# Kernel tuning notes

Measured on AMD Instinct MI355X. Metric: run time of the kernel, lower is better.

The kernel has to match this reference:

```python
"""One inference step of a hybrid decoder trunk (Hymba-style parallel head groups: S5 diagonal SSM group + short gated convolution group) with macaron half-step SwiGLU FFNs, for two request groups sharing one set of weights.

Inputs:
  x_prompt      (BATCH, SEQ, D_MODEL)          new sequences, positions 0..SEQ-1
  x_sample      (DEC_BATCH, DEC_SEQ, D_MODEL)  new tokens at positions PAST_LEN..PAST_LEN+DEC_SEQ-1
  state_ssm_re  (DEPTH, DEC_BATCH, N_SSM_GROUPS, SSM_STATE)  real part of carried S5 state
  state_ssm_im  (DEPTH, DEC_BATCH, N_SSM_GROUPS, SSM_STATE)  imaginary part of carried S5 state
  state_conv    (DEPTH, DEC_BATCH, CONV_K-1, CONV_WIDTH)     last CONV_K-1 conv input rows
  followed by the per-layer weights (leading DEPTH axis) and final_norm (D_MODEL,).

Output tuple:
  (y_prompt (BATCH, SEQ, D_MODEL),
   y_sample (DEC_BATCH, DEC_SEQ, D_MODEL),
   new_ssm_re_prompt (DEPTH, BATCH, N_SSM_GROUPS, SSM_STATE),
   new_ssm_im_prompt (DEPTH, BATCH, N_SSM_GROUPS, SSM_STATE),
   new_conv_prompt   (DEPTH, BATCH, CONV_K-1, CONV_WIDTH),
   new_ssm_re_sample (DEPTH, DEC_BATCH, N_SSM_GROUPS, SSM_STATE),
   new_ssm_im_sample (DEPTH, DEC_BATCH, N_SSM_GROUPS, SSM_STATE),
   new_conv_sample   (DEPTH, DEC_BATCH, CONV_K-1, CONV_WIDTH))
"""
import math
import jax, jax.numpy as jnp
from jax import lax

D_MODEL = 1024
BATCH = 8
SEQ = 2048
DEPTH = 1
DEC_BATCH = 128
DEC_SEQ = 1

MIX_WIDTH = D_MODEL
SSM_WIDTH = MIX_WIDTH // 2
CONV_WIDTH = MIX_WIDTH - SSM_WIDTH
SSM_GROUP = 16
N_SSM_GROUPS = SSM_WIDTH // SSM_GROUP
SSM_STATE = 64
CONV_K = 3
D_FF = 2816
IN_PROJ_WIDTH = SSM_WIDTH + 3 * CONV_WIDTH
EPS = 1e-6
DT_MIN = 1e-3
DT_MAX = 1e-1


def rmsnorm(x, g):
    xf = x.astype(jnp.float32)
    r = lax.rsqrt(jnp.mean(xf * xf, axis=-1, keepdims=True) + EPS)
    return (xf * r * g.astype(jnp.float32)).astype(x.dtype)


def swiglu(x, w_gate, w_up, w_down):
    return (jax.nn.silu(x @ w_gate) * (x @ w_up)) @ w_down


def s5_discretize(lam_re, lam_im, log_dt, b_re, b_im):
    f32 = jnp.float32
    dt = jnp.exp(log_dt.astype(f32))[:, None]
    lr = lam_re.astype(f32)
    li = lam_im.astype(f32)
    mag = jnp.exp(lr * dt)
    ab_re = mag * jnp.cos(li * dt)
    ab_im = mag * jnp.sin(li * dt)
    den = lr * lr + li * li
    nr = ab_re - 1.0
    ni = ab_im
    coef_re = ((nr * lr + ni * li) / den)[..., None]
    coef_im = ((ni * lr - nr * li) / den)[..., None]
    br = b_re.astype(f32)
    bi = b_im.astype(f32)
    bb_re = coef_re * br - coef_im * bi
    bb_im = coef_re * bi + coef_im * br
    return ab_re, ab_im, bb_re, bb_im


def _complex_affine_combine(e1, e2):
    a1r, a1i, b1r, b1i = e1
    a2r, a2i, b2r, b2i = e2
    return (a1r * a2r - a1i * a2i,
            a1r * a2i + a1i * a2r,
            a2r * b1r - a2i * b1i + b2r,
            a2r * b1i + a2i * b1r + b2i)


def s5_mixer(u, h0_re, h0_im, lam_re, lam_im, log_dt, b_re, b_im, c_re, c_im, d_skip, w_glu, b_glu):
    f32 = jnp.float32
    bsz, seq_len, _ = u.shape
    uf = u.astype(f32)
    ug = uf.reshape(bsz, seq_len, N_SSM_GROUPS, SSM_GROUP)
    ab_re, ab_im, bb_re, bb_im = s5_discretize(lam_re, lam_im, log_dt, b_re, b_im)
    bu_re = jnp.einsum('blgc,gpc->blgp', ug, bb_re)
    bu_im = jnp.einsum('blgc,gpc->blgp', ug, bb_im)
    h0r = h0_re.astype(f32)
    h0i = h0_im.astype(f32)
    bu_re = bu_re.at[:, 0].add(ab_re * h0r - ab_im * h0i)
    bu_im = bu_im.at[:, 0].add(ab_re * h0i + ab_im * h0r)
    a_re = jnp.broadcast_to(ab_re, bu_re.shape)
    a_im = jnp.broadcast_to(ab_im, bu_im.shape)
    _, _, x_re, x_im = lax.associative_scan(_complex_affine_combine, (a_re, a_im, bu_re, bu_im), axis=1)
    y = (jnp.einsum('blgp,gcp->blgc', x_re, c_re.astype(f32))
         - jnp.einsum('blgp,gcp->blgc', x_im, c_im.astype(f32)))
    y = y.reshape(bsz, seq_len, SSM_WIDTH) + d_skip.astype(f32) * uf
    z = jax.nn.gelu(y)
    out = z * jax.nn.sigmoid(z @ w_glu.astype(f32) + b_glu.astype(f32))
    return out.astype(u.dtype), x_re[:, -1], x_im[:, -1]


def short_conv_mixer(x_in, gate_b, gate_c, buf, conv_w):
    seq_len = x_in.shape[1]
    v = gate_c * x_in
    vp = jnp.concatenate([buf.astype(v.dtype), v], axis=1)
    z = conv_w[0] * vp[:, 0:seq_len]
    for k in range(1, CONV_K):
        z = z + conv_w[k] * vp[:, k:k + seq_len]
    return gate_b * z, vp[:, -(CONV_K - 1):]


def decoder_layer(x, h_re, h_im, conv_buf,
                  ffn1_norm, ffn1_w_gate, ffn1_w_up, ffn1_w_down,
                  mix_norm, w_in,
                  ssm_lambda_re, ssm_lambda_im, ssm_log_dt, ssm_b_re, ssm_b_im,
                  ssm_c_re, ssm_c_im, ssm_d, ssm_w_glu, ssm_b_glu,
                  conv_w, w_out,
                  ffn2_norm, ffn2_w_gate, ffn2_w_up, ffn2_w_down):
    h = x + 0.5 * swiglu(rmsnorm(x, ffn1_norm), ffn1_w_gate, ffn1_w_up, ffn1_w_down)
    p = rmsnorm(h, mix_norm) @ w_in
    u = p[..., :SSM_WIDTH]
    x_conv = p[..., SSM_WIDTH:SSM_WIDTH + CONV_WIDTH]
    gate_b = p[..., SSM_WIDTH + CONV_WIDTH:SSM_WIDTH + 2 * CONV_WIDTH]
    gate_c = p[..., SSM_WIDTH + 2 * CONV_WIDTH:]
    s_out, new_re, new_im = s5_mixer(u, h_re, h_im, ssm_lambda_re, ssm_lambda_im, ssm_log_dt,
                                     ssm_b_re, ssm_b_im, ssm_c_re, ssm_c_im, ssm_d, ssm_w_glu, ssm_b_glu)
    c_out, new_buf = short_conv_mixer(x_conv, gate_b, gate_c, conv_buf, conv_w)
    h = h + jnp.concatenate([s_out, c_out.astype(s_out.dtype)], axis=-1) @ w_out
    h = h + 0.5 * swiglu(rmsnorm(h, ffn2_norm), ffn2_w_gate, ffn2_w_up, ffn2_w_down)
    return h, new_re, new_im, new_buf


def setup_inputs(seed: int = 0) -> dict:
    key = jax.random.key(seed)
    ks = jax.random.split(key, 40)
    f32 = jnp.float32

    def nrm(k, shape, scale):
        return scale * jax.random.normal(k, shape, f32)

    n_idx = jnp.arange(SSM_STATE, dtype=f32)
    gp = (DEPTH, N_SSM_GROUPS, SSM_STATE)
    return {
        "x_prompt": nrm(ks[0], (BATCH, SEQ, D_MODEL), 1.0),
        "x_sample": nrm(ks[1], (DEC_BATCH, DEC_SEQ, D_MODEL), 1.0),
        "state_ssm_re": nrm(ks[2], (DEPTH, DEC_BATCH, N_SSM_GROUPS, SSM_STATE), 0.1),
        "state_ssm_im": nrm(ks[3], (DEPTH, DEC_BATCH, N_SSM_GROUPS, SSM_STATE), 0.1),
        "state_conv": nrm(ks[4], (DEPTH, DEC_BATCH, CONV_K - 1, CONV_WIDTH), 1.0),
        "ffn1_norm": 1.0 + nrm(ks[5], (DEPTH, D_MODEL), 0.02),
        "ffn1_w_gate": nrm(ks[6], (DEPTH, D_MODEL, D_FF), D_MODEL ** -0.5),
        "ffn1_w_up": nrm(ks[7], (DEPTH, D_MODEL, D_FF), D_MODEL ** -0.5),
        "ffn1_w_down": nrm(ks[8], (DEPTH, D_FF, D_MODEL), D_FF ** -0.5),
        "mix_norm": 1.0 + nrm(ks[9], (DEPTH, D_MODEL), 0.02),
        "w_in": nrm(ks[10], (DEPTH, D_MODEL, IN_PROJ_WIDTH), D_MODEL ** -0.5),
        "ssm_lambda_re": -0.5 + nrm(ks[11], gp, 0.01),
        "ssm_lambda_im": math.pi * n_idx + nrm(ks[12], gp, 0.01),
        "ssm_log_dt": jax.random.uniform(ks[13], (DEPTH, N_SSM_GROUPS), f32,
                                         minval=math.log(DT_MIN), maxval=math.log(DT_MAX)),
        "ssm_b_re": nrm(ks[14], (DEPTH, N_SSM_GROUPS, SSM_STATE, SSM_GROUP), (2 * SSM_GROUP) ** -0.5),
        "ssm_b_im": nrm(ks[15], (DEPTH, N_SSM_GROUPS, SSM_STATE, SSM_GROUP), (2 * SSM_GROUP) ** -0.5),
        "ssm_c_re": nrm(ks[16], (DEPTH, N_SSM_GROUPS, SSM_GROUP, SSM_STATE), SSM_STATE ** -0.5),
        "ssm_c_im": nrm(ks[17], (DEPTH, N_SSM_GROUPS, SSM_GROUP, SSM_STATE), SSM_STATE ** -0.5),
        "ssm_d": nrm(ks[18], (DEPTH, SSM_WIDTH), 1.0),
        "ssm_w_glu": nrm(ks[19], (DEPTH, SSM_WIDTH, SSM_WIDTH), SSM_WIDTH ** -0.5),
        "ssm_b_glu": nrm(ks[20], (DEPTH, SSM_WIDTH), 0.02),
        "conv_w": nrm(ks[21], (DEPTH, CONV_K, CONV_WIDTH), CONV_K ** -0.5),
        "w_out": nrm(ks[22], (DEPTH, MIX_WIDTH, D_MODEL), MIX_WIDTH ** -0.5),
        "ffn2_norm": 1.0 + nrm(ks[23], (DEPTH, D_MODEL), 0.02),
        "ffn2_w_gate": nrm(ks[24], (DEPTH, D_MODEL, D_FF), D_MODEL ** -0.5),
        "ffn2_w_up": nrm(ks[25], (DEPTH, D_MODEL, D_FF), D_MODEL ** -0.5),
        "ffn2_w_down": nrm(ks[26], (DEPTH, D_FF, D_MODEL), D_FF ** -0.5),
        "final_norm": 1.0 + nrm(ks[27], (D_MODEL,), 0.02),
    }


def reference(x_prompt, x_sample, state_ssm_re, state_ssm_im, state_conv,
              ffn1_norm, ffn1_w_gate, ffn1_w_up, ffn1_w_down,
              mix_norm, w_in,
              ssm_lambda_re, ssm_lambda_im, ssm_log_dt, ssm_b_re, ssm_b_im,
              ssm_c_re, ssm_c_im, ssm_d, ssm_w_glu, ssm_b_glu,
              conv_w, w_out,
              ffn2_norm, ffn2_w_gate, ffn2_w_up, ffn2_w_down,
              final_norm):
    n_prompt = x_prompt.shape[0]
    hp = x_prompt
    hs = x_sample
    p_re, p_im, p_conv, s_re, s_im, s_conv = [], [], [], [], [], []
    for l in range(DEPTH):
        lw = (ffn1_norm[l], ffn1_w_gate[l], ffn1_w_up[l], ffn1_w_down[l],
              mix_norm[l], w_in[l],
              ssm_lambda_re[l], ssm_lambda_im[l], ssm_log_dt[l], ssm_b_re[l], ssm_b_im[l],
              ssm_c_re[l], ssm_c_im[l], ssm_d[l], ssm_w_glu[l], ssm_b_glu[l],
              conv_w[l], w_out[l],
              ffn2_norm[l], ffn2_w_gate[l], ffn2_w_up[l], ffn2_w_down[l])
        zero_h = jnp.zeros((n_prompt, N_SSM_GROUPS, SSM_STATE), jnp.float32)
        zero_buf = jnp.zeros((n_prompt, CONV_K - 1, CONV_WIDTH), x_prompt.dtype)
        hp, r_p, i_p, b_p = decoder_layer(hp, zero_h, zero_h, zero_buf, *lw)
        hs, r_s, i_s, b_s = decoder_layer(hs, state_ssm_re[l], state_ssm_im[l], state_conv[l], *lw)
        p_re.append(r_p); p_im.append(i_p); p_conv.append(b_p)
        s_re.append(r_s); s_im.append(i_s); s_conv.append(b_s)
    y_prompt = rmsnorm(hp, final_norm)
    y_sample = rmsnorm(hs, final_norm)
    new_ssm_re_prompt = jnp.stack(p_re, axis=0)
    new_ssm_im_prompt = jnp.stack(p_im, axis=0)
    new_conv_prompt = jnp.stack(p_conv, axis=0)
    new_ssm_re_sample = jnp.stack(s_re, axis=0)
    new_ssm_im_sample = jnp.stack(s_im, axis=0)
    new_conv_sample = jnp.stack(s_conv, axis=0)
    return (y_prompt, y_sample, new_ssm_re_prompt, new_ssm_im_prompt, new_conv_prompt,
            new_ssm_re_sample, new_ssm_im_sample, new_conv_sample)
```

## Files before the change

kernel.hip:

```cpp
#include <hip/hip_runtime.h>
#include <hip/hip_cooperative_groups.h>
#include <cstdio>
#include <cstdint>
namespace cg = cooperative_groups;

#define LAS __attribute__((address_space(3)))
typedef unsigned short bf16_t;
typedef short bf16x8 __attribute__((ext_vector_type(8)));
typedef float f32x4 __attribute__((ext_vector_type(4)));
typedef float f32x16 __attribute__((ext_vector_type(16)));
typedef unsigned u32x4 __attribute__((ext_vector_type(4)));
typedef unsigned u32x2 __attribute__((ext_vector_type(2)));

constexpr int DM = 1024, NPROMPT = 16384, NSAMP = 128, MROWS = NPROMPT + NSAMP, MP = 16640, DFF = 2816, SEQ = 2048, NBATCH = 8;
constexpr int NG = 32, NS = 64, PW = 2048, SSMW = 512;
constexpr int TCH = 128, NCH = SEQ / TCH;
constexpr float EPS = 1e-6f;
constexpr int NWAVES = 8, NTHREADS = 512;
constexpr int LDS_BYTES = 147456;

constexpr size_t O_REP = (size_t)MROWS * DM, O_IMP = O_REP + 16384, O_CVP = O_IMP + 16384, O_RES = O_CVP + 8192, O_IMS = O_RES + 262144, O_CVS = O_IMS + 262144;

constexpr size_t MiB = 1u << 20;
constexpr size_t WS_SS = 0;
// ... 291 lines not shown
            while (__hip_atomic_load(pcnt + u.pm, __ATOMIC_RELAXED, __HIP_MEMORY_SCOPE_AGENT) < 4u) { __builtin_amdgcn_s_sleep(1); if (++sp > (1u << 22)) break; }
            __builtin_amdgcn_fence(__ATOMIC_ACQUIRE, "agent");
            asm volatile("s_waitcnt vmcnt(0)" ::: "memory");
        }
        asm volatile("s_waitcnt vmcnt(0) lgkmcnt(0)" ::: "memory"); __builtin_amdgcn_s_barrier(); asm volatile("" ::: "memory");
        float sv[2][4]; f32x4 gnv[2][2];
#pragma unroll
        for (int ai = 0; ai < 2; ++ai)
#pragma unroll
            for (int m = 0; m < 4; ++m) sv[ai][m] = __hip_atomic_load(ssn + u.pm * 256 + ai * 128 + wr * 64 + m * 16 + fr, __ATOMIC_RELAXED, __HIP_MEMORY_SCOPE_AGENT);
#pragma unroll
        for (int bj = 0; bj < 2; ++bj)
#pragma unroll
            for (int n = 0; n < 2; ++n) gnv[bj][n] = *(const f32x4*)(gamma + u.pn * 256 + bj * 128 + wc * 32 + 8 * fq + 4 * n);
#pragma unroll
        for (int ai = 0; ai < 2; ++ai)
#pragma unroll
            for (int m = 0; m < 4; ++m) {
                const int row = u.pm * 256 + ai * 128 + wr * 64 + m * 16 + fr;
                const float rs = __builtin_amdgcn_rsqf(sv[ai][m] * (1.0f / DM) + EPS);
#pragma unroll
                for (int bj = 0; bj < 2; ++bj)
#pragma unroll
                    for (int n = 0; n < 2; ++n) {
                        const int col = u.pn * 256 + bj * 128 + wc * 32 + 8 * fq + 4 * n;
                        *(f32x4*)(out + (size_t)row * DM + col) = acc[ai][bj][m][n] * rs * gnv[bj][n];
                    }
            }
    }
};
struct EpiInProj {
    static constexpr bool PERM = true;
    bf16_t* p; const float* ss;
    __device__ __forceinline__ void operator()(const f32x4 (&acc)[2][2][4][2], const pg8::Unit& u, int wr, int wc, int fr, int fq) const {
        float ssv[2][4];
#pragma unroll
        for (int ai = 0; ai < 2; ++ai)
#pragma unroll
            for (int m = 0; m < 4; ++m) ssv[ai][m] = ss[u.pm * 256 + ai * 128 + wr * 64 + m * 16 + fr];
#pragma unroll
        for (int ai = 0; ai < 2; ++ai)
#pragma unroll
            for (int m = 0; m < 4; ++m) {
                const int row = u.pm * 256 + ai * 128 + wr * 64 + m * 16 + fr;
                const float rs = __builtin_amdgcn_rsqf(ssv[ai][m] * (1.0f / DM) + EPS);
#pragma unroll
                for (int bj = 0; bj < 2; ++bj) {
                    const f32x4 a = acc[ai][bj][m][0] * rs, b = acc[ai][bj][m][1] * rs;
                    u32x4 w; w.x = pk2(a[0], a[1]); w.y = pk2(a[2], a[3]); w.z = pk2(b[0], b[1]); w.w = pk2(b[2], b[3]);
                    *(u32x4*)(p + (size_t)row * PW + u.pn * 256 + bj * 128 + wc * 32 + 8 * fq) = w;
                }
            }
    }
};
struct EpiGlu {
    static constexpr bool PERM = true;
    const bf16_t* z; const float* bias; bf16_t* mix;
    __device__ __forceinline__ void operator()(const f32x4 (&acc)[2][2][4][2], const pg8::Unit& u, int wr, int wc, int fr, int fq) const {
#pragma unroll
        for (int bj = 0; bj < 2; ++bj) {
            const int col = u.pn * 256 + bj * 128 + wc * 32 + 8 * fq;
            const f32x4 b0 = *(const f32x4*)(bias + col), b1 = *(const f32x4*)(bias + col + 4);
            u32x4 zv[2][4];
#pragma unroll
            for (int ai = 0; ai < 2; ++ai)
#pragma unroll
                for (int m = 0; m < 4; ++m) zv[ai][m] = *(const u32x4*)(z + (size_t)(u.pm * 256 + ai * 128 + wr * 64 + m * 16 + fr) * SSMW + col);
#pragma unroll
            for (int ai = 0; ai < 2; ++ai)
#pragma unroll
                for (int m = 0; m < 4; ++m) {
                    const int row = u.pm * 256 + ai * 128 + wr * 64 + m * 16 + fr;
                    const u32x4 zz = zv[ai][m];
                    const f32x4 a = acc[ai][bj][m][0] + b0, b = acc[ai][bj][m][1] + b1;
                    u32x4 w;
                    w.x = pk2(bflo(zz.x) * sigmoidf_(a[0]), bfhi(zz.x) * sigmoidf_(a[1]));
                    w.y = pk2(bflo(zz.y) * sigmoidf_(a[2]), bfhi(zz.y) * sigmoidf_(a[3]));
                    w.z = pk2(bflo(zz.z) * sigmoidf_(b[0]), bfhi(zz.z) * sigmoidf_(b[1]));
                    w.w = pk2(bflo(zz.w) * sigmoidf_(b[2]), bfhi(zz.w) * sigmoidf_(b[3]));
                    *(u32x4*)(mix + (size_t)row * DM + col) = w;
                }
        }
    }
// ... 52 lines not shown
        sq = wave_sum(sq);
        if (lane == 0) red[wave] = sq;
    }
    __syncthreads();
    if (wave < 4) {
        const float tot = (red[0] + red[1]) + (red[2] + red[3]);
        const float rs = __builtin_amdgcn_rsqf(tot * (1.0f / DM) + EPS);
        const f32x4 gn = *(const f32x4*)(gamma + col);
        *(f32x4*)(out + (size_t)row * DM + col) = hv * rs * gn;
    }
}

__device__ __forceinline__ void transpose_item(const float* W, int N, int k0, int n0, bf16_t* WT, int K, int drow0, const float* gain, LAS float* scr, int lane) {
    float wv[32];
    const float* wp = W + (size_t)(k0 + (lane >> 5)) * N + n0 + (lane & 31);
#pragma unroll
    for (int i = 0; i < 32; ++i) wv[i] = wp[(size_t)(2 * i) * N];
    const float gsc = gain ? gain[k0 + lane] : 1.0f;
#pragma unroll
    for (int i = 0; i < 32; ++i) { const int kk = 2 * i + (lane >> 5); scr[kk * 33 + (lane & 31)] = wv[i] * __shfl(gsc, kk); }
    LDS_WAIT();
    const int c = lane & 7;
#pragma unroll
    for (int j = 0; j < 4; ++j) { const int n = (lane >> 3) + 8 * j; const LAS float* s = scr + (8 * c) * 33 + n;
        u32x4 o; o.x = pk2(s[0 * 33], s[1 * 33]); o.y = pk2(s[2 * 33], s[3 * 33]); o.z = pk2(s[4 * 33], s[5 * 33]); o.w = pk2(s[6 * 33], s[7 * 33]);
        *(u32x4*)(WT + (size_t)(drow0 + n) * K + k0 + 8 * c) = o; }
    LDS_WAIT();
}
template <int GU>
__device__ __forceinline__ void transpose_matrix(const float* W, int K, int N, bf16_t* WT, const float* gain, LAS float* scr, int lane, int gw, int NGW) {
    const int nblk = N / 32, nitems = (K / 64) * nblk;
    for (int it = gw; it < nitems; it += NGW) {
        const int kb = it / nblk, nb = it % nblk, n0 = nb * 32;
        const int drow0 = GU == 0 ? n0 : (256 * (n0 / 128) + (n0 % 128) + (GU == 2 ? 128 : 0));
        transpose_item(W, N, kb * 64, n0, WT, K, drow0, gain, scr, lane);
    }
}

__device__ __forceinline__ int tau32(int r) { return (r & 3) + 4 * (r >> 3) + 16 * ((r >> 2) & 1); }
constexpr int XS_STRIDE = 272, XS_BYTES = 32 * XS_STRIDE;

template <int MODE>
__device__ __forceinline__ void ssm_item(const Params& P, LAS unsigned char* xs, int lane, int item) {
    unsigned char* ws = P.ws;
    const bf16_t* pb = (const bf16_t*)(ws + WS_P);
    bf16_t* zb = (bf16_t*)(ws + WS_Z);
    const float2* tab_ab = (const float2*)(ws + WS_TAB + T_AB);
    const float2* tab_ab16 = (const float2*)(ws + WS_TAB + T_AB16);
    const float2* tab_ab128 = (const float2*)(ws + WS_TAB + T_AB128);
    float2* Eb = (float2*)(ws + WS_E);
    const int c = lane & 31, h = lane >> 5;
    int g, b = 0, ch = 0, row0, nblk;
    if (MODE == 2) { g = item & 31; const int sb = item >> 5; row0 = NPROMPT + sb * 32; nblk = 1; b = sb * 32; }
    else { g = item & 31; ch = (item >> 5) % NCH; b = item / (32 * NCH); row0 = b * SEQ + ch * TCH; nblk = TCH / 32; }
    const float2 a0 = tab_ab[g * 64 + c], a1 = tab_ab[g * 64 + c + 32];
    bf16x8 bfr[4];
#pragma unroll
    for (int nt = 0; nt < 4; ++nt) bfr[nt] = *(const bf16x8*)(ws + WS_TAB + T_BF + ((size_t)(g * 4 + nt) * 64 + lane) * 16);
    bf16x8 cfr[4];
    f32x4 dsk4 = (f32x4){0.f, 0.f, 0.f, 0.f};
    if (MODE != 0) {
#pragma unroll
        for (int kk = 0; kk < 4; ++kk) cfr[kk] = *(const bf16x8*)(ws + WS_TAB + T_CF + ((size_t)(g * 4 + kk) * 64 + lane) * 16);
        dsk4 = *(const f32x4*)(P.in[18] + g * 16 + 4 * (lane >> 4));
    }
    float X0r = 0.f, X0i = 0.f, X1r = 0.f, X1i = 0.f;
    if (MODE == 1) {
        const float2 p0 = tab_ab128[g * 64 + c], p1 = tab_ab128[g * 64 + c + 32];
        const float2* e0p = Eb + ((size_t)(b * NCH) * 32 + g) * 64 + c;
        for (int cc0 = 0; cc0 < ch; cc0 += 4) {
            float2 e0[4], e1[4];
#pragma unroll
            for (int q = 0; q < 4; ++q) { const int cc = (cc0 + q < ch) ? cc0 + q : ch - 1; e0[q] = e0p[(size_t)cc * 2048]; e1[q] = e0p[(size_t)cc * 2048 + 32]; }
#pragma unroll
            for (int q = 0; q < 4; ++q) if (cc0 + q < ch) {
                const float t0r = p0.x * X0r - p0.y * X0i + e0[q].x, t0i = p0.x * X0i + p0.y * X0r + e0[q].y; X0r = t0r; X0i = t0i;
                const float t1r = p1.x * X1r - p1.y * X1i + e1[q].x, t1i = p1.x * X1i + p1.y * X1r + e1[q].y; X1r = t1r; X1i = t1i;
            }
        }
    }
    const int tok = tau32(c);
    constexpr int NBLK = (MODE == 2) ? 1 : TCH / 32;
    bf16x8 afr[NBLK];
#pragma unroll
    for (int blk = 0; blk < NBLK; ++blk) afr[blk] = *(const bf16x8*)(pb + (size_t)(row0 + blk * 32 + tok) * PW + g * 16 + 8 * h);
#pragma unroll
    for (int blk = 0; blk < NBLK; ++blk) {
        const int rb = row0 + blk * 32;
        const bf16x8 af = afr[blk];
        u32x2 uraw[2];
        if (MODE != 0) {
#pragma unroll
            for (int tb = 0; tb < 2; ++tb) uraw[tb] = *(const u32x2*)(pb + (size_t)(rb + tb * 16 + (lane & 15)) * PW + g * 16 + 4 * (lane >> 4));
        }
        f32x16 D0, D1, D2, D3;
        {
            f32x16 zz;
#pragma unroll
            for (int i = 0; i < 16; ++i) zz[i] = 0.f;
            D0 = __builtin_amdgcn_mfma_f32_32x32x16_bf16(af, bfr[0], zz, 0, 0, 0);
            D1 = __builtin_amdgcn_mfma_f32_32x32x16_bf16(af, bfr[1], zz, 0, 0, 0);
            D2 = __builtin_amdgcn_mfma_f32_32x32x16_bf16(af, bfr[2], zz, 0, 0, 0);
            D3 = __builtin_amdgcn_mfma_f32_32x32x16_bf16(af, bfr[3], zz, 0, 0, 0);
        }
        if (MODE == 2) {
            const float* sre = P.in[2]; const float* sim = P.in[3];
            float* ore = P.out + O_RES; float* oim = P.out + O_IMS;
            float h0r[16], h0i[16], h1r[16], h1i[16];
#pragma unroll
            for (int s = 0; s < 16; ++s) {
                const size_t o = ((size_t)(b + s + 16 * h) * 32 + g) * 64 + c;
                h0r[s] = sre[o]; h0i[s] = sim[o]; h1r[s] = sre[o + 32]; h1i[s] = sim[o + 32];
            }
#pragma unroll
            for (int s = 0; s < 16; ++s) {
                const size_t o = ((size_t)(b + s + 16 * h) * 32 + g) * 64 + c;
                D0[s] += a0.x * h0r[s] - a0.y * h0i[s]; D2[s] += a0.x * h0i[s] + a0.y * h0r[s];
                D1[s] += a1.x * h1r[s] - a1.y * h1i[s]; D3[s] += a1.x * h1i[s] + a1.y * h1r[s];
                ore[o] = D0[s]; oim[o] = D2[s]; ore[o + 32] = D1[s]; oim[o + 32] = D3[s];
            }
        } else {
            float x0r = h ? 0.f : X0r, x0i = h ? 0.f : X0i, x1r = h ? 0.f : X1r, x1i = h ? 0.f : X1i;
#pragma unroll
            for (int s = 0; s < 16; ++s) {
                const float n0r = a0.x * x0r - a0.y * x0i + D0[s], n0i = a0.x * x0i + a0.y * x0r + D2[s];
                const float n1r = a1.x * x1r - a1.y * x1i + D1[s], n1i = a1.x * x1i + a1.y * x1r + D3[s];
// ... 2 lines not shown
            }
            const float y0r = __shfl(x0r, c), y0i = __shfl(x0i, c), y1r = __shfl(x1r, c), y1i = __shfl(x1i, c);
            if (MODE == 0) {
                const float2 q0 = tab_ab16[g * 64 + c], q1 = tab_ab16[g * 64 + c + 32];
                const float e0r = x0r + q0.x * y0r - q0.y * y0i, e0i = x0i + q0.x * y0i + q0.y * y0r;
                const float e1r = x1r + q1.x * y1r - q1.y * y1i, e1i = x1i + q1.x * y1i + q1.y * y1r;
                X0r = __shfl(e0r, c + 32); X0i = __shfl(e0i, c + 32); X1r = __shfl(e1r, c + 32); X1i = __shfl(e1i, c + 32);
            } else {
                float c0r = h ? y0r : 0.f, c0i = h ? y0i : 0.f, c1r = h ? y1r : 0.f, c1i = h ? y1i : 0.f;
#pragma unroll
                for (int s = 0; s < 16; ++s) {
                    const float n0r = a0.x * c0r - a0.y * c0i, n0i = a0.x * c0i + a0.y * c0r;
                    const float n1r = a1.x * c1r - a1.y * c1i, n1i = a1.x * c1i + a1.y * c1r;
                    c0r = n0r; c0i = n0i; c1r = n1r; c1i = n1i;
                    D0[s] += c0r; D2[s] += c0i; D1[s] += c1r; D3[s] += c1i;
                }
                X0r = __shfl(D0[15], c + 32); X0i = __shfl(D2[15], c + 32); X1r = __shfl(D1[15], c + 32); X1i = __shfl(D3[15], c + 32);
            }
        }
        if (MODE != 0) {
#pragma unroll
            for (int s = 0; s < 16; ++s) {
                u32x2 w; w.x = cvt_pk_bf16(D0[s], D2[s]); w.y = cvt_pk_bf16(D1[s], D3[s]);
                *(LAS u32x2*)(xs + (s + 16 * h) * XS_STRIDE + c * 8) = w;
            }
            LDS_WAIT();
            const int chn = lane & 15, q = lane >> 4;
#pragma unroll
            for (int tb = 0; tb < 2; ++tb) {
                f32x4 y = (f32x4){0.f, 0.f, 0.f, 0.f};
#pragma unroll
                for (int kk = 0; kk < 4; ++kk) {
                    const bf16x8 xa = *(const LAS bf16x8*)(xs + (tb * 16 + chn) * XS_STRIDE + kk * 64 + q * 16);
                    y = __builtin_amdgcn_mfma_f32_16x16x32_bf16(cfr[kk], xa, y, 0, 0, 0);
                }
                {
                    const int row = rb + tb * 16 + chn;
                    const u32x2 uu = uraw[tb];
                    const float z0 = gelu_tanh(y[0] + dsk4[0] * bflo(uu.x)), z1 = gelu_tanh(y[1] + dsk4[1] * bfhi(uu.x));
                    const float z2 = gelu_tanh(y[2] + dsk4[2] * bflo(uu.y)), z3 = gelu_tanh(y[3] + dsk4[3] * bfhi(uu.y));
                    u32x2 w; w.x = cvt_pk_bf16(z0, z1); w.y = cvt_pk_bf16(z2, z3);
                    *(u32x2*)(zb + (size_t)row * SSMW + g * 16 + 4 * q) = w;
                }
            }
            LDS_WAIT();
        }
    }
    if (MODE == 0) {
        if (h == 0) { Eb[((size_t)(b * NCH + ch) * 32 + g) * 64 + c] = make_float2(X0r, X0i); Eb[((size_t)(b * NCH + ch) * 32 + g) * 64 + c + 32] = make_float2(X1r, X1i); }
    }
    if (MODE == 1) {
        if (ch == NCH - 1 && h == 0) {
            float* ore = P.out + O_REP; float* oim = P.out + O_IMP; const size_t o = ((size_t)b * 32 + g) * 64 + c;
            ore[o] = X0r; oim[o] = X0i; ore[o + 32] = X1r; oim[o + 32] = X1i;
        }
    }
}

template <int MODE>
__device__ __forceinline__ void ssm_pair_item(const Params& P, LAS unsigned char* xs, int lane, int item) {
    unsigned char* ws = P.ws;
    const bf16_t* pb = (const bf16_t*)(ws + WS_P);
    bf16_t* zb = (bf16_t*)(ws + WS_Z);
    const float2* tab_ab = (const float2*)(ws + WS_TAB + T_AB);
    const float2* tab_ab128 = (const float2*)(ws + WS_TAB + T_AB128);
    float2* Eb = (float2*)(ws + WS_E);
    const int c = lane & 31, h = lane >> 5;
    const int g = item & 31, ch = (item >> 5) % NCH, bp = item / (32 * NCH);
    const int bh = 2 * bp + h;
    const float2 a0 = tab_ab[g * 64 + c], a1 = tab_ab[g * 64 + c + 32];
    bf16x8 bfr[4];
#pragma unroll
    for (int nt = 0; nt < 4; ++nt) bfr[nt] = *(const bf16x8*)(ws + WS_TAB + T_BF + ((size_t)(g * 4 + nt) * 64 + lane) * 16);
    bf16x8 cfr[4];
    f32x4 dsk4 = (f32x4){0.f, 0.f, 0.f, 0.f};
    if (MODE != 0) {
#pragma unroll
        for (int kk = 0; kk < 4; ++kk) cfr[kk] = *(const bf16x8*)(ws + WS_TAB + T_CF + ((size_t)(g * 4 + kk) * 64 + lane) * 16);
        dsk4 = *(const f32x4*)(P.in[18] + g * 16 + 4 * (lane >> 4));
    }
    float x0r = 0.f, x0i = 0.f, x1r = 0.f, x1i = 0.f;
    if (MODE == 1) {
        const float2 p0 = tab_ab128[g * 64 + c], p1 = tab_ab128[g * 64 + c + 32];
        const float2* e0p = Eb + ((size_t)(bh * NCH) * 32 + g) * 64 + c;
        for (int cc0 = 0; cc0 < ch; cc0 += 4) {
            float2 e0[4], e1[4];
#pragma unroll
            for (int q = 0; q < 4; ++q) { const int cc = (cc0 + q < ch) ? cc0 + q : ch - 1; e0[q] = e0p[(size_t)cc * 2048]; e1[q] = e0p[(size_t)cc * 2048 + 32]; }
#pragma unroll
            for (int q = 0; q < 4; ++q) if (cc0 + q < ch) {
                const float t0r = p0.x * x0r - p0.y * x0i + e0[q].x, t0i = p0.x * x0i + p0.y * x0r + e0[q].y; x0r = t0r; x0i = t0i;
                const float t1r = p1.x * x1r - p1.y * x1i + e1[q].x, t1i = p1.x * x1i + p1.y * x1r + e1[q].y; x1r = t1r; x1i = t1i;
            }
        }
    }
    const int tok = tau32(c);
    const int arow0 = (2 * bp + (tok >> 4)) * SEQ + ch * TCH + (tok & 15);
    constexpr int NSB = TCH / 16;
#pragma unroll 1
    for (int sq4 = 0; sq4 < NSB / 4; ++sq4) {
    bf16x8 afr[4];
#pragma unroll
    for (int s4 = 0; s4 < 4; ++s4) afr[s4] = *(const bf16x8*)(pb + (size_t)(arow0 + (sq4 * 4 + s4) * 16) * PW + g * 16 + 8 * h);
#pragma unroll
    for (int s4 = 0; s4 < 4; ++s4) {
        const int sb = sq4 * 4 + s4;
        const int rb0 = (2 * bp) * SEQ + ch * TCH + sb * 16;
        const bf16x8 af = afr[s4];
        u32x2 uraw[2];
        if (MODE != 0) {
#pragma unroll
            for (int tb = 0; tb < 2; ++tb) uraw[tb] = *(const u32x2*)(pb + (size_t)(rb0 + tb * SEQ + (lane & 15)) * PW + g * 16 + 4 * (lane >> 4));
        }
        f32x16 D0, D1, D2, D3;
        {
            f32x16 zz;
#pragma unroll
            for (int i = 0; i < 16; ++i) zz[i] = 0.f;
            D0 = __builtin_amdgcn_mfma_f32_32x32x16_bf16(af, bfr[0], zz, 0, 0, 0);
            D1 = __builtin_amdgcn_mfma_f32_32x32x16_bf16(af, bfr[1], zz, 0, 0, 0);
            D2 = __builtin_amdgcn_mfma_f32_32x32x16_bf16(af, bfr[2], zz, 0, 0, 0);
            D3 = __builtin_amdgcn_mfma_f32_32x32x16_bf16(af, bfr[3], zz, 0, 0, 0);
        }
#pragma unroll
        for (int s = 0; s < 16; ++s) {
            const float n0r = a0.x * x0r - a0.y * x0i + D0[s], n0i = a0.x * x0i + a0.y * x0r + D2[s];
            const float n1r = a1.x * x1r - a1.y * x1i + D1[s], n1i = a1.x * x1i + a1.y * x1r + D3[s];
            x0r = n0r; x0i = n0i; x1r = n1r; x1i = n1i;
            D0[s] = x0r; D2[s] = x0i; D1[s] = x1r; D3[s] = x1i;
        }
        if (MODE != 0) {
#pragma unroll
            for (int s = 0; s < 16; ++s) {
                u32x2 w; w.x = cvt_pk_bf16(D0[s], D2[s]); w.y = cvt_pk_bf16(D1[s], D3[s]);
                *(LAS u32x2*)(xs + (s + 16 * h) * XS_STRIDE + c * 8) = w;
            }
            LDS_WAIT();
            const int chn = lane & 15, q = lane >> 4;
#pragma unroll
            for (int tb = 0; tb < 2; ++tb) {
                f32x4 y = (f32x4){0.f, 0.f, 0.f, 0.f};
#pragma unroll
                for (int kk = 0; kk < 4; ++kk) {
                    const bf16x8 xa = *(const LAS bf16x8*)(xs + (tb * 16 + chn) * XS_STRIDE + kk * 64 + q * 16);
                    y = __builtin_amdgcn_mfma_f32_16x16x32_bf16(cfr[kk], xa, y, 0, 0, 0);
                }
                {
                    const int row = rb0 + tb * SEQ + chn;
                    const u32x2 uu = uraw[tb];
                    const float z0 = gelu_tanh(y[0] + dsk4[0] * bflo(uu.x)), z1 = gelu_tanh(y[1] + dsk4[1] * bfhi(uu.x));
                    const float z2 = gelu_tanh(y[2] + dsk4[2] * bflo(uu.y)), z3 = gelu_tanh(y[3] + dsk4[3] * bfhi(uu.y));
                    u32x2 w; w.x = cvt_pk_bf16(z0, z1); w.y = cvt_pk_bf16(z2, z3);
                    *(u32x2*)(zb + (size_t)row * SSMW + g * 16 + 4 * q) = w;
                }
            }
            LDS_WAIT();
        }
        __builtin_amdgcn_sched_barrier(0);
    }
    }
    if (MODE == 0) {
        Eb[((size_t)(bh * NCH + ch) * 32 + g) * 64 + c] = make_float2(x0r, x0i); Eb[((size_t)(bh * NCH + ch) * 32 + g) * 64 + c + 32] = make_float2(x1r, x1i);
    }
    if (MODE == 1) {
        if (ch == NCH - 1) {
            float* ore = P.out + O_REP; float* oim = P.out + O_IMP; const size_t o = ((size_t)bh * 32 + g) * 64 + c;
            ore[o] = x0r; oim[o] = x0i; ore[o + 32] = x1r; oim[o + 32] = x1i;
        }
    }
}

__device__ __forceinline__ void conv_items(const Params& P, int it0, int it1, int stride) {
    unsigned char* ws = P.ws;
    const bf16_t* pbuf = (const bf16_t*)(ws + WS_P);
    bf16_t* mix = (bf16_t*)(ws + WS_MIX);
    const float* cw = P.in[21]; const float* scv = P.in[4];
        for (int it = it0; it < it1; it += stride) {
            const int row = it >> 6, c8 = (it & 63) * 8;
            const bf16_t* pr = pbuf + (size_t)row * PW;
            const u32x4 xc = *(const u32x4*)(pr + 512 + c8), gb = *(const u32x4*)(pr + 1024 + c8), gc = *(const u32x4*)(pr + 1536 + c8);
            float v0[8], v1[8], v2[8], gbf[8];
#pragma unroll
            for (int q = 0; q < 4; ++q) { v0[2 * q] = bflo(xc[q]) * bflo(gc[q]); v0[2 * q + 1] = bfhi(xc[q]) * bfhi(gc[q]); gbf[2 * q] = bflo(gb[q]); gbf[2 * q + 1] = bfhi(gb[q]); }
            if (row < NPROMPT) {
                const int t = row & (SEQ - 1);
                if (t >= 1) { const u32x4 x1 = *(const u32x4*)(pr - PW + 512 + c8), g1 = *(const u32x4*)(pr - PW + 1536 + c8);
#pragma unroll
                    for (int q = 0; q < 4; ++q) { v1[2 * q] = bflo(x1[q]) * bflo(g1[q]); v1[2 * q + 1] = bfhi(x1[q]) * bfhi(g1[q]); } }
                else {
#pragma unroll
                    for (int q = 0; q < 8; ++q) v1[q] = 0.f; }
                if (t >= 2) { const u32x4 x2 = *(const u32x4*)(pr - 2 * PW + 512 + c8), g2 = *(const u32x4*)(pr - 2 * PW + 1536 + c8);
#pragma unroll
                    for (int q = 0; q < 4; ++q) { v2[2 * q] = bflo(x2[q]) * bflo(g2[q]); v2[2 * q + 1] = bfhi(x2[q]) * bfhi(g2[q]); } }
                else {
#pragma unroll
                    for (int q = 0; q < 8; ++q) v2[q] = 0.f; }
                if (t == SEQ - 1) { float* o = P.out + O_CVP + (size_t)(row >> 11) * 1024 + c8;
#pragma unroll
                    for (int q = 0; q < 8; ++q) { o[q] = v1[q]; o[512 + q] = v0[q]; } }
            } else {
                const int sb = row - NPROMPT; const float* bf = scv + (size_t)sb * 1024 + c8;
#pragma unroll
                for (int q = 0; q < 8; ++q) { v2[q] = bf[q]; v1[q] = bf[512 + q]; }
                float* o = P.out + O_CVS + (size_t)sb * 1024 + c8;
#pragma unroll
                for (int q = 0; q < 8; ++q) { o[q] = v1[q]; o[512 + q] = v0[q]; }
            }
            float co[8];
#pragma unroll
            for (int q = 0; q < 8; ++q) co[q] = gbf[q] * (cw[c8 + q] * v2[q] + cw[512 + c8 + q] * v1[q] + cw[1024 + c8 + q] * v0[q]);
            u32x4 w; w.x = pk2(co[0], co[1]); w.y = pk2(co[2], co[3]); w.z = pk2(co[4], co[5]); w.w = pk2(co[6], co[7]);
            *(u32x4*)(mix + (size_t)row * DM + 512 + c8) = w;
        }
}

typedef __attribute__((address_space(1))) unsigned gu32;
#define XB_TMO      128
#define XB_XCNT(j)  (256  + 64 * (j))
#define XB_XSUB(j)  (1280 + 64 * (j))
#define XB_XGEN(j)  (2304 + 64 * (j))
#define XB_TOP      3328
#define XB_TOPGEN   3392
#define XCD_BAR_WORDS 3456
#define XB_SPIN_CAP (1u << 18)

__device__ __forceinline__ unsigned xb_ld(unsigned* p)              { return __hip_atomic_load(p, __ATOMIC_RELAXED, __HIP_MEMORY_SCOPE_AGENT); }
// ... 124 lines not shown
                    const int st = (nt & 1) * 32 + (ln & 31), part = nt >> 1, chn = 8 * (ln >> 5) + j;
                    const int gi = g * 64 + st;
                    const float dt = expf(ldt[g]); const float lr = lre[gi], li = lim[gi];
                    const float mag = expf(lr * dt); const float th = li * dt;
                    const float ar = mag * cosf(th), ai = mag * sinf(th);
                    const float den = lr * lr + li * li, nr = ar - 1.0f, ni = ai;
                    const float cr = (nr * lr + ni * li) / den, ci = (ni * lr - nr * li) / den;
                    const float br = bre[(size_t)gi * 16 + chn], bi = bim[(size_t)gi * 16 + chn];
                    const float v = part == 0 ? (cr * br - ci * bi) : (cr * bi + ci * br);
                    t_bf[i] = (bf16_t)f2bf(v);
                }
                {
                    const int kk = nt, k = kk * 32 + 8 * (ln >> 4) + j, chn = ln & 15, cc = k >> 2, sel = k & 3;
                    const int st = cc + ((sel >> 1) ? 32 : 0);
                    const size_t ci_ = ((size_t)g * 16 + chn) * 64 + st;
                    const float v = (sel & 1) ? -cim[ci_] : cre[ci_];
                    t_cf[i] = (bf16_t)f2bf(v);
                }
            }
        }
    }
    if (gridDim.y == 7) grid.sync();
    xcd_barrier(xbar);

    {
        pg8::Gemm g{ab, (const bf16_t*)(ws + WS_WGU1), MP, 2 * DFF, DM}; pg8::SplitOrder S; S.init(2 * DFF, DM, 1, G, bid);
        EpiGateUp E{act, ss};
        pg8::gemm_phase<EpiGateUp, pg8::SplitOrder, true, true>(lds, g, S, E, pg8::SplitCtx{nullptr, nullptr, 1});
        const int first_idle = (65 * 22) % G;
        if (bid >= first_idle) {
            LAS float* scr = (LAS float*)(lds + wave * 16384);
            const int w2 = (bid - first_idle) * NWAVES + wave, NW2 = (G - first_idle) * NWAVES;
            transpose_matrix<0>(P.in[8], DFF, DM, (bf16_t*)(ws + WS_WD1), nullptr, scr, lane, w2, NW2);
            transpose_matrix<0>(P.in[10], DM, PW, (bf16_t*)(ws + WS_WIN), P.in[9], scr, lane, w2, NW2);
            transpose_matrix<0>(P.in[19], SSMW, SSMW, (bf16_t*)(ws + WS_WGLU), nullptr, scr, lane, w2, NW2);
            transpose_matrix<0>(P.in[22], DM, DM, (bf16_t*)(ws + WS_WOUT), nullptr, scr, lane, w2, NW2);
        }
    }
    xcd_barrier(xbar);
    {
        pg8::Gemm g{act, (const bf16_t*)(ws + WS_WD1), MP, DM, DFF}; pg8::SplitOrder S; S.init(DM, DFF, 22, G, bid);
        EpiResid<false> E{xp, xsamp, ab, ss + MP, 0.5f};
        pg8::gemm_phase<EpiResid<false>, pg8::SplitOrder, true, true>(lds, g, S, E, pg8::SplitCtx{(float*)(ws + WS_PART), (unsigned*)(ws + WS_CNT), 22});
        sample_finalize<true, true, 22>((const float*)(ws + WS_PART), (unsigned*)(ws + WS_CNT), 22, 88, xsamp, P.out, ab, ss + MP, 0.5f, bid, wave, lane, tid, lds);
    }
    xcd_barrier(xbar);
    {
        pg8::Gemm g{ab, (const bf16_t*)(ws + WS_WIN), MP, PW, DM}; pg8::SplitOrder S; S.init(PW, DM, 1, G, bid, 1);
        EpiInProj E{pbuf, ss + MP};
        pg8::gemm_phase<EpiInProj, pg8::SplitOrder, true, true>(lds, g, S, E, pg8::SplitCtx{nullptr, nullptr, 1});
    }
    xcd_barrier(xbar);
    if (bid < 8) {
        pg8::Gemm g{ab, (const bf16_t*)(ws + WS_WIN), MP, PW, DM}; pg8::SplitOrder S; S.init(PW, DM, 1, G, bid, 2);
        EpiInProj E{pbuf, ss + MP};
        pg8::gemm_phase<EpiInProj, pg8::SplitOrder, true, true>(lds, g, S, E, pg8::SplitCtx{nullptr, nullptr, 1});
    } else {
        LAS unsigned char* xs = lds + wave * XS_BYTES;
        const int gw4 = (bid - 8) * NWAVES + wave, NGW4 = (G - 8) * NWAVES;
        for (int it = gw4; it < NBATCH * NCH * 32; it += NGW4) { if (((it >> 5) % NCH) != NCH - 1) ssm_item<0>(P, xs, lane, it); }
        conv_items(P, (bid - 8) * NTHREADS + tid, NPROMPT * 64, (G - 8) * NTHREADS);
    }
    xcd_barrier(xbar);
    {
        LAS unsigned char* xs = lds + wave * XS_BYTES;
        for (int it = gw; it < (NBATCH / 2) * NCH * 32 + (NSAMP / 32) * 32; it += NGW) {
            if (it < (NBATCH / 2) * NCH * 32) ssm_pair_item<1>(P, xs, lane, it); else ssm_item<2>(P, xs, lane, it - (NBATCH / 2) * NCH * 32);
// ... 67 lines not shown
```

Before: 773.0 us.

## Fuse conv x*gate product into in-proj epilogue via interleaved weight layout

The in-projection weight is transposed with a new column permutation so the conv input and conv gate columns land in the same output tile. The GEMM epilogue then multiplies them and writes only the product, so the conv phase reads one fewer stream per tap. The SSM output phase also swaps the MFMA operand order and changes u/z loads and stores to per-element scalar accesses. That lowers conv-phase memory traffic, but the scalar 2-byte loads and stores in the SSM epilogue may cost more than they save.

After: 769.3 us. Within noise of the previous version (-0.5%).

```diff
diff --git a/kernel.hip b/kernel.hip
--- a/kernel.hip
+++ b/kernel.hip
@@ -347,23 +347,26 @@
 struct EpiInProj {
     static constexpr bool PERM = true;
     bf16_t* p; const float* ss;
-    __device__ __forceinline__ void operator()(const f32x4 (&acc)[2][2][4][2], const pg8::Unit& u, int wr, int wc, int fr, int fq) const {
-        float ssv[2][4];
-#pragma unroll
-        for (int ai = 0; ai < 2; ++ai)
-#pragma unroll
-            for (int m = 0; m < 4; ++m) ssv[ai][m] = ss[u.pm * 256 + ai * 128 + wr * 64 + m * 16 + fr];
+    __device__ __forceinline__ void operator()(const f32x4 (&acc)[2][2][4][2], const pg8::Unit& u, int wr, int wc, int fr_, int fq_) const {
+        int fr = fr_, fq = fq_; asm volatile("" : "+v"(fr), "+v"(fq));
 #pragma unroll
         for (int ai = 0; ai < 2; ++ai)
 #pragma unroll
             for (int m = 0; m < 4; ++m) {
                 const int row = u.pm * 256 + ai * 128 + wr * 64 + m * 16 + fr;
-                const float rs = __builtin_amdgcn_rsqf(ssv[ai][m] * (1.0f / DM) + EPS);
-#pragma unroll
-                for (int bj = 0; bj < 2; ++bj) {
-                    const f32x4 a = acc[ai][bj][m][0] * rs, b = acc[ai][bj][m][1] * rs;
+                const float rs = __builtin_amdgcn_rsqf(ss[row] * (1.0f / DM) + EPS);
+                if (u.pn < 4) {
+#pragma unroll
+                    for (int bj = 0; bj < 2; ++bj) {
+                        const f32x4 a = acc[ai][bj][m][0] * rs, b = acc[ai][bj][m][1] * rs;
+                        u32x4 w; w.x = pk2(a[0], a[1]); w.y = pk2(a[2], a[3]); w.z = pk2(b[0], b[1]); w.w = pk2(b[2], b[3]);
+                        *(u32x4*)(p + (size_t)row * PW + u.pn * 256 + bj * 128 + wc * 32 + 8 * fq) = w;
+                    }
+                } else {
+                    const float r2 = rs * rs;
+                    const f32x4 a = acc[ai][0][m][0] * acc[ai][1][m][0] * r2, b = acc[ai][0][m][1] * acc[ai][1][m][1] * r2;
                     u32x4 w; w.x = pk2(a[0], a[1]); w.y = pk2(a[2], a[3]); w.z = pk2(b[0], b[1]); w.w = pk2(b[2], b[3]);
-                    *(u32x4*)(p + (size_t)row * PW + u.pn * 256 + bj * 128 + wc * 32 + 8 * fq) = w;
+                    *(u32x4*)(p + (size_t)row * PW + 1024 + (u.pn - 4) * 128 + wc * 32 + 8 * fq) = w;
                 }
             }
     }
@@ -482,7 +485,12 @@
     const int nblk = N / 32, nitems = (K / 64) * nblk;
     for (int it = gw; it < nitems; it += NGW) {
         const int kb = it / nblk, nb = it % nblk, n0 = nb * 32;
-        const int drow0 = GU == 0 ? n0 : (256 * (n0 / 128) + (n0 % 128) + (GU == 2 ? 128 : 0));
+        int drow0;
+        if (GU == 0) drow0 = n0;
+        else if (GU == 3) {
+            const int seg = n0 >> 9, j = n0 & 511;
+            drow0 = seg == 0 ? j : seg == 2 ? 512 + j : (4 + (j >> 7)) * 256 + (j & 127) + (seg == 3 ? 128 : 0);
+        } else drow0 = 256 * (n0 / 128) + (n0 % 128) + (GU == 2 ? 128 : 0);
         transpose_item(W, N, kb * 64, n0, WT, K, drow0, gain, scr, lane);
     }
 }
@@ -508,11 +516,11 @@
 #pragma unroll
     for (int nt = 0; nt < 4; ++nt) bfr[nt] = *(const bf16x8*)(ws + WS_TAB + T_BF + ((size_t)(g * 4 + nt) * 64 + lane) * 16);
     bf16x8 cfr[4];
-    f32x4 dsk4 = (f32x4){0.f, 0.f, 0.f, 0.f};
+    float dsk = 0.f;
     if (MODE != 0) {
 #pragma unroll
         for (int kk = 0; kk < 4; ++kk) cfr[kk] = *(const bf16x8*)(ws + WS_TAB + T_CF + ((size_t)(g * 4 + kk) * 64 + lane) * 16);
-        dsk4 = *(const f32x4*)(P.in[18] + g * 16 + 4 * (lane >> 4));
+        dsk = P.in[18][g * 16 + (lane & 15)];
     }
     float X0r = 0.f, X0i = 0.f, X1r = 0.f, X1i = 0.f;
     if (MODE == 1) {
@@ -538,10 +546,12 @@
     for (int blk = 0; blk < NBLK; ++blk) {
         const int rb = row0 + blk * 32;
         const bf16x8 af = afr[blk];
-        u32x2 uraw[2];
+        unsigned short uraw[8];
         if (MODE != 0) {
 #pragma unroll
-            for (int tb = 0; tb < 2; ++tb) uraw[tb] = *(const u32x2*)(pb + (size_t)(rb + tb * 16 + (lane & 15)) * PW + g * 16 + 4 * (lane >> 4));
+            for (int tb = 0; tb < 2; ++tb)
+#pragma unroll
+                for (int r = 0; r < 4; ++r) uraw[tb * 4 + r] = pb[(size_t)(rb + tb * 16 + 4 * (lane >> 4) + r) * PW + g * 16 + (lane & 15)];
         }
         f32x16 D0, D1, D2, D3;
         {
@@ -610,15 +620,14 @@
 #pragma unroll
                 for (int kk = 0; kk < 4; ++kk) {
                     const bf16x8 xa = *(const LAS bf16x8*)(xs + (tb * 16 + chn) * XS_STRIDE + kk * 64 + q * 16);
-                    y = __builtin_amdgcn_mfma_f32_16x16x32_bf16(cfr[kk], xa, y, 0, 0, 0);
+                    y = __builtin_amdgcn_mfma_f32_16x16x32_bf16(xa, cfr[kk], y, 0, 0, 0);
                 }
-                {
-                    const int row = rb + tb * 16 + chn;
-                    const u32x2 uu = uraw[tb];
-                    const float z0 = gelu_tanh(y[0] + dsk4[0] * bflo(uu.x)), z1 = gelu_tanh(y[1] + dsk4[1] * bfhi(uu.x));
-                    const float z2 = gelu_tanh(y[2] + dsk4[2] * bflo(uu.y)), z3 = gelu_tanh(y[3] + dsk4[3] * bfhi(uu.y));
-                    u32x2 w; w.x = cvt_pk_bf16(z0, z1); w.y = cvt_pk_bf16(z2, z3);
-                    *(u32x2*)(zb + (size_t)row * SSMW + g * 16 + 4 * q) = w;
+#pragma unroll
+                for (int r = 0; r < 4; ++r) {
+                    const int row = rb + tb * 16 + 4 * q + r;
+                    const float uv = bf2f(uraw[tb * 4 + r]);
+                    const float zz = gelu_tanh(y[r] + dsk * uv);
+                    zb[(size_t)row * SSMW + g * 16 + chn] = (bf16_t)(cvt_pk_bf16(zz, 0.f) & 0xffffu);
                 }
             }
             LDS_WAIT();
@@ -651,11 +660,11 @@
 #pragma unroll
     for (int nt = 0; nt < 4; ++nt) bfr[nt] = *(const bf16x8*)(ws + WS_TAB + T_BF + ((size_t)(g * 4 + nt) * 64 + lane) * 16);
     bf16x8 cfr[4];
-    f32x4 dsk4 = (f32x4){0.f, 0.f, 0.f, 0.f};
+    float dsk = 0.f;
     if (MODE != 0) {
 #pragma unroll
         for (int kk = 0; kk < 4; ++kk) cfr[kk] = *(const bf16x8*)(ws + WS_TAB + T_CF + ((size_t)(g * 4 + kk) * 64 + lane) * 16);
-        dsk4 = *(const f32x4*)(P.in[18] + g * 16 + 4 * (lane >> 4));
+        dsk = P.in[18][g * 16 + (lane & 15)];
     }
     float x0r = 0.f, x0i = 0.f, x1r = 0.f, x1i = 0.f;
     if (MODE == 1) {
@@ -685,10 +694,12 @@
         const int sb = sq4 * 4 + s4;
         const int rb0 = (2 * bp) * SEQ + ch * TCH + sb * 16;
         const bf16x8 af = afr[s4];
-        u32x2 uraw[2];
+        unsigned short uraw[8];
         if (MODE != 0) {
 #pragma unroll
-            for (int tb = 0; tb < 2; ++tb) uraw[tb] = *(const u32x2*)(pb + (size_t)(rb0 + tb * SEQ + (lane & 15)) * PW + g * 16 + 4 * (lane >> 4));
+            for (int tb = 0; tb < 2; ++tb)
+#pragma unroll
+                for (int r = 0; r < 4; ++r) uraw[tb * 4 + r] = pb[(size_t)(rb0 + tb * SEQ + 4 * (lane >> 4) + r) * PW + g * 16 + (lane & 15)];
         }
         f32x16 D0, D1, D2, D3;
         {
@@ -721,15 +732,14 @@
 #pragma unroll
                 for (int kk = 0; kk < 4; ++kk) {
                     const bf16x8 xa = *(const LAS bf16x8*)(xs + (tb * 16 + chn) * XS_STRIDE + kk * 64 + q * 16);
-                    y = __builtin_amdgcn_mfma_f32_16x16x32_bf16(cfr[kk], xa, y, 0, 0, 0);
+                    y = __builtin_amdgcn_mfma_f32_16x16x32_bf16(xa, cfr[kk], y, 0, 0, 0);
                 }
-                {
-                    const int row = rb0 + tb * SEQ + chn;
-                    const u32x2 uu = uraw[tb];
-                    const float z0 = gelu_tanh(y[0] + dsk4[0] * bflo(uu.x)), z1 = gelu_tanh(y[1] + dsk4[1] * bfhi(uu.x));
-                    const float z2 = gelu_tanh(y[2] + dsk4[2] * bflo(uu.y)), z3 = gelu_tanh(y[3] + dsk4[3] * bfhi(uu.y));
-                    u32x2 w; w.x = cvt_pk_bf16(z0, z1); w.y = cvt_pk_bf16(z2, z3);
-                    *(u32x2*)(zb + (size_t)row * SSMW + g * 16 + 4 * q) = w;
+#pragma unroll
+                for (int r = 0; r < 4; ++r) {
+                    const int row = rb0 + tb * SEQ + 4 * q + r;
+                    const float uv = bf2f(uraw[tb * 4 + r]);
+                    const float zz = gelu_tanh(y[r] + dsk * uv);
+                    zb[(size_t)row * SSMW + g * 16 + chn] = (bf16_t)(cvt_pk_bf16(zz, 0.f) & 0xffffu);
                 }
             }
             LDS_WAIT();
@@ -756,21 +766,21 @@
         for (int it = it0; it < it1; it += stride) {
             const int row = it >> 6, c8 = (it & 63) * 8;
             const bf16_t* pr = pbuf + (size_t)row * PW;
-            const u32x4 xc = *(const u32x4*)(pr + 512 + c8), gb = *(const u32x4*)(pr + 1024 + c8), gc = *(const u32x4*)(pr + 1536 + c8);
+            const u32x4 vc = *(const u32x4*)(pr + 1024 + c8), gb = *(const u32x4*)(pr + 512 + c8);
             float v0[8], v1[8], v2[8], gbf[8];
 #pragma unroll
-            for (int q = 0; q < 4; ++q) { v0[2 * q] = bflo(xc[q]) * bflo(gc[q]); v0[2 * q + 1] = bfhi(xc[q]) * bfhi(gc[q]); gbf[2 * q] = bflo(gb[q]); gbf[2 * q + 1] = bfhi(gb[q]); }
+            for (int q = 0; q < 4; ++q) { v0[2 * q] = bflo(vc[q]); v0[2 * q + 1] = bfhi(vc[q]); gbf[2 * q] = bflo(gb[q]); gbf[2 * q + 1] = bfhi(gb[q]); }
             if (row < NPROMPT) {
                 const int t = row & (SEQ - 1);
-                if (t >= 1) { const u32x4 x1 = *(const u32x4*)(pr - PW + 512 + c8), g1 = *(const u32x4*)(pr - PW + 1536 + c8);
-#pragma unroll
-                    for (int q = 0; q < 4; ++q) { v1[2 * q] = bflo(x1[q]) * bflo(g1[q]); v1[2 * q + 1] = bfhi(x1[q]) * bfhi(g1[q]); } }
+                if (t >= 1) { const u32x4 x1 = *(const u32x4*)(pr - PW + 1024 + c8);
+#pragma unroll
+                    for (int q = 0; q < 4; ++q) { v1[2 * q] = bflo(x1[q]); v1[2 * q + 1] = bfhi(x1[q]); } }
                 else {
 #pragma unroll
                     for (int q = 0; q < 8; ++q) v1[q] = 0.f; }
-                if (t >= 2) { const u32x4 x2 = *(const u32x4*)(pr - 2 * PW + 512 + c8), g2 = *(const u32x4*)(pr - 2 * PW + 1536 + c8);
-#pragma unroll
-                    for (int q = 0; q < 4; ++q) { v2[2 * q] = bflo(x2[q]) * bflo(g2[q]); v2[2 * q + 1] = bfhi(x2[q]) * bfhi(g2[q]); } }
+                if (t >= 2) { const u32x4 x2 = *(const u32x4*)(pr - 2 * PW + 1024 + c8);
+#pragma unroll
+                    for (int q = 0; q < 4; ++q) { v2[2 * q] = bflo(x2[q]); v2[2 * q + 1] = bfhi(x2[q]); } }
                 else {
 #pragma unroll
                     for (int q = 0; q < 8; ++q) v2[q] = 0.f; }
@@ -961,7 +971,7 @@
             LAS float* scr = (LAS float*)(lds + wave * 16384);
             const int w2 = (bid - first_idle) * NWAVES + wave, NW2 = (G - first_idle) * NWAVES;
             transpose_matrix<0>(P.in[8], DFF, DM, (bf16_t*)(ws + WS_WD1), nullptr, scr, lane, w2, NW2);
-            transpose_matrix<0>(P.in[10], DM, PW, (bf16_t*)(ws + WS_WIN), P.in[9], scr, lane, w2, NW2);
+            transpose_matrix<3>(P.in[10], DM, PW, (bf16_t*)(ws + WS_WIN), P.in[9], scr, lane, w2, NW2);
             transpose_matrix<0>(P.in[19], SSMW, SSMW, (bf16_t*)(ws + WS_WGLU), nullptr, scr, lane, w2, NW2);
             transpose_matrix<0>(P.in[22], DM, DM, (bf16_t*)(ws + WS_WOUT), nullptr, scr, lane, w2, NW2);
         }
```

## Fuse conv input gating into in-projection epilogue via interleaved weight layout

Applied to the files above, without the earlier changes.

Reorders the transposed in-projection weight so the conv input and conv gate columns land in adjacent 128-column halves of one tile. The GEMM epilogue for those tiles then writes their elementwise product (scaled by the squared RMS factor) instead of two separate outputs. The conv stage loads one precomputed product per row instead of two tensors, which cuts global reads in the conv pass. In exchange, the weight permutation logic and the epilogue branch become more complex, and the product is rounded to bf16 before the convolution, which slightly changes numerics.

Result: no change. 769.0 us (-0.5%).

```diff
diff --git a/kernel.hip b/kernel.hip
--- a/kernel.hip
+++ b/kernel.hip
@@ -347,23 +347,26 @@
 struct EpiInProj {
     static constexpr bool PERM = true;
     bf16_t* p; const float* ss;
-    __device__ __forceinline__ void operator()(const f32x4 (&acc)[2][2][4][2], const pg8::Unit& u, int wr, int wc, int fr, int fq) const {
-        float ssv[2][4];
-#pragma unroll
-        for (int ai = 0; ai < 2; ++ai)
-#pragma unroll
-            for (int m = 0; m < 4; ++m) ssv[ai][m] = ss[u.pm * 256 + ai * 128 + wr * 64 + m * 16 + fr];
+    __device__ __forceinline__ void operator()(const f32x4 (&acc)[2][2][4][2], const pg8::Unit& u, int wr, int wc, int fr_, int fq_) const {
+        int fr = fr_, fq = fq_; asm volatile("" : "+v"(fr), "+v"(fq));
 #pragma unroll
         for (int ai = 0; ai < 2; ++ai)
 #pragma unroll
             for (int m = 0; m < 4; ++m) {
                 const int row = u.pm * 256 + ai * 128 + wr * 64 + m * 16 + fr;
-                const float rs = __builtin_amdgcn_rsqf(ssv[ai][m] * (1.0f / DM) + EPS);
-#pragma unroll
-                for (int bj = 0; bj < 2; ++bj) {
-                    const f32x4 a = acc[ai][bj][m][0] * rs, b = acc[ai][bj][m][1] * rs;
+                const float rs = __builtin_amdgcn_rsqf(ss[row] * (1.0f / DM) + EPS);
+                if (u.pn < 4) {
+#pragma unroll
+                    for (int bj = 0; bj < 2; ++bj) {
+                        const f32x4 a = acc[ai][bj][m][0] * rs, b = acc[ai][bj][m][1] * rs;
+                        u32x4 w; w.x = pk2(a[0], a[1]); w.y = pk2(a[2], a[3]); w.z = pk2(b[0], b[1]); w.w = pk2(b[2], b[3]);
+                        *(u32x4*)(p + (size_t)row * PW + u.pn * 256 + bj * 128 + wc * 32 + 8 * fq) = w;
+                    }
+                } else {
+                    const float r2 = rs * rs;
+                    const f32x4 a = acc[ai][0][m][0] * acc[ai][1][m][0] * r2, b = acc[ai][0][m][1] * acc[ai][1][m][1] * r2;
                     u32x4 w; w.x = pk2(a[0], a[1]); w.y = pk2(a[2], a[3]); w.z = pk2(b[0], b[1]); w.w = pk2(b[2], b[3]);
-                    *(u32x4*)(p + (size_t)row * PW + u.pn * 256 + bj * 128 + wc * 32 + 8 * fq) = w;
+                    *(u32x4*)(p + (size_t)row * PW + 1024 + (u.pn - 4) * 128 + wc * 32 + 8 * fq) = w;
                 }
             }
     }
@@ -482,7 +485,12 @@
     const int nblk = N / 32, nitems = (K / 64) * nblk;
     for (int it = gw; it < nitems; it += NGW) {
         const int kb = it / nblk, nb = it % nblk, n0 = nb * 32;
-        const int drow0 = GU == 0 ? n0 : (256 * (n0 / 128) + (n0 % 128) + (GU == 2 ? 128 : 0));
+        int drow0;
+        if (GU == 0) drow0 = n0;
+        else if (GU == 3) {
+            const int seg = n0 >> 9, j = n0 & 511;
+            drow0 = seg == 0 ? j : seg == 2 ? 512 + j : (4 + (j >> 7)) * 256 + (j & 127) + (seg == 3 ? 128 : 0);
+        } else drow0 = 256 * (n0 / 128) + (n0 % 128) + (GU == 2 ? 128 : 0);
         transpose_item(W, N, kb * 64, n0, WT, K, drow0, gain, scr, lane);
     }
 }
@@ -756,21 +764,21 @@
         for (int it = it0; it < it1; it += stride) {
             const int row = it >> 6, c8 = (it & 63) * 8;
             const bf16_t* pr = pbuf + (size_t)row * PW;
-            const u32x4 xc = *(const u32x4*)(pr + 512 + c8), gb = *(const u32x4*)(pr + 1024 + c8), gc = *(const u32x4*)(pr + 1536 + c8);
+            const u32x4 vc = *(const u32x4*)(pr + 1024 + c8), gb = *(const u32x4*)(pr + 512 + c8);
             float v0[8], v1[8], v2[8], gbf[8];
 #pragma unroll
-            for (int q = 0; q < 4; ++q) { v0[2 * q] = bflo(xc[q]) * bflo(gc[q]); v0[2 * q + 1] = bfhi(xc[q]) * bfhi(gc[q]); gbf[2 * q] = bflo(gb[q]); gbf[2 * q + 1] = bfhi(gb[q]); }
+            for (int q = 0; q < 4; ++q) { v0[2 * q] = bflo(vc[q]); v0[2 * q + 1] = bfhi(vc[q]); gbf[2 * q] = bflo(gb[q]); gbf[2 * q + 1] = bfhi(gb[q]); }
             if (row < NPROMPT) {
                 const int t = row & (SEQ - 1);
-                if (t >= 1) { const u32x4 x1 = *(const u32x4*)(pr - PW + 512 + c8), g1 = *(const u32x4*)(pr - PW + 1536 + c8);
-#pragma unroll
-                    for (int q = 0; q < 4; ++q) { v1[2 * q] = bflo(x1[q]) * bflo(g1[q]); v1[2 * q + 1] = bfhi(x1[q]) * bfhi(g1[q]); } }
+                if (t >= 1) { const u32x4 x1 = *(const u32x4*)(pr - PW + 1024 + c8);
+#pragma unroll
+                    for (int q = 0; q < 4; ++q) { v1[2 * q] = bflo(x1[q]); v1[2 * q + 1] = bfhi(x1[q]); } }
                 else {
 #pragma unroll
                     for (int q = 0; q < 8; ++q) v1[q] = 0.f; }
-                if (t >= 2) { const u32x4 x2 = *(const u32x4*)(pr - 2 * PW + 512 + c8), g2 = *(const u32x4*)(pr - 2 * PW + 1536 + c8);
-#pragma unroll
-                    for (int q = 0; q < 4; ++q) { v2[2 * q] = bflo(x2[q]) * bflo(g2[q]); v2[2 * q + 1] = bfhi(x2[q]) * bfhi(g2[q]); } }
+                if (t >= 2) { const u32x4 x2 = *(const u32x4*)(pr - 2 * PW + 1024 + c8);
+#pragma unroll
+                    for (int q = 0; q < 4; ++q) { v2[2 * q] = bflo(x2[q]); v2[2 * q + 1] = bfhi(x2[q]); } }
                 else {
 #pragma unroll
                     for (int q = 0; q < 8; ++q) v2[q] = 0.f; }
@@ -961,7 +969,7 @@
             LAS float* scr = (LAS float*)(lds + wave * 16384);
             const int w2 = (bid - first_idle) * NWAVES + wave, NW2 = (G - first_idle) * NWAVES;
             transpose_matrix<0>(P.in[8], DFF, DM, (bf16_t*)(ws + WS_WD1), nullptr, scr, lane, w2, NW2);
-            transpose_matrix<0>(P.in[10], DM, PW, (bf16_t*)(ws + WS_WIN), P.in[9], scr, lane, w2, NW2);
+            transpose_matrix<3>(P.in[10], DM, PW, (bf16_t*)(ws + WS_WIN), P.in[9], scr, lane, w2, NW2);
             transpose_matrix<0>(P.in[19], SSMW, SSMW, (bf16_t*)(ws + WS_WGLU), nullptr, scr, lane, w2, NW2);
             transpose_matrix<0>(P.in[22], DM, DM, (bf16_t*)(ws + WS_WOUT), nullptr, scr, lane, w2, NW2);
         }
```
